# Optimization experiments

Hardware: AMD Instinct MI355X
Metric: run time of the kernel (lower is better)

The kernel has to match this reference:

```python
import math
import jax, jax.numpy as jnp
from jax import lax

D_MODEL = 1024
BATCH = 8
SEQ = 4096
DEPTH = 2

CHUNK = 64
N_META = 16
Q_BLOCK = 128
EPS = 1e-6
N_BRANCH = 4

CONV_W = D_MODEL // 4
CONV_K = 3
MLSTM_HEADS = 4
MLSTM_HEAD_DIM = D_MODEL // 16
MLSTM_W = MLSTM_HEADS * MLSTM_HEAD_DIM
S5_GROUP_CH = 16
S5_W = D_MODEL // 4
S5_GROUPS = S5_W // S5_GROUP_CH
S5_STATE = 64
S5_DT_MIN = 1e-3
S5_DT_MAX = 1e-1
S5_C_SCALE = 0.5
MLA_HEADS = 8
MLA_NOPE = 64
MLA_ROPE = 32
MLA_V = 64
MLA_Q_LORA = 3 * D_MODEL // 8
MLA_KV_LORA = D_MODEL // 4
ROPE_THETA = 10000.0
MLA_W = MLA_HEADS * MLA_V

BRANCH_WIDTHS = (CONV_W, MLSTM_W, S5_W, MLA_W)
D_FF = 4 * D_MODEL

IN_SPLITS = (
    N_BRANCH * D_MODEL,
    CONV_W, CONV_W, CONV_W,
    MLSTM_W, MLSTM_W, MLSTM_W, MLSTM_W,
    MLSTM_HEADS, MLSTM_HEADS,
    S5_W,
    MLA_Q_LORA, MLA_KV_LORA, MLA_ROPE,
)
IN_W = sum(IN_SPLITS)


def rmsnorm(x, g):
    xf = x.astype(jnp.float32)
    var = jnp.mean(xf * xf, axis=-1, keepdims=True)
    return (xf * lax.rsqrt(var + EPS) * g.astype(jnp.float32)).astype(x.dtype)


def split_cols(h):
    parts, start = [], 0
    for w in IN_SPLITS:
        parts.append(h[..., start:start + w])
        start += w
    return parts


def apply_rope(x, cos, sin):
    xf = x.astype(jnp.float32)
    half = xf.shape[-1] // 2
    x1, x2 = xf[..., :half], xf[..., half:]
    return jnp.concatenate([x1 * cos - x2 * sin, x2 * cos + x1 * sin], axis=-1).astype(x.dtype)


def short_conv_mixer(b_gate, c_gate, val, conv_w):
    u = c_gate * val
    y = lax.conv_general_dilated(
        u, conv_w[:, None, :].astype(u.dtype), window_strides=(1,),
        padding=[(CONV_K - 1, 0)], dimension_numbers=("NWC", "WIO", "NWC"),
        feature_group_count=CONV_W)
    return b_gate * y


def mlstm_mixer(q, k, v, o, ig_pre, fg_pre, gate_b, norm_g):
    bsz, L, _ = q.shape
    H, d = MLSTM_HEADS, MLSTM_HEAD_DIM
    n_chunks = L // CHUNK
    f32 = jnp.float32
    qf = q.astype(f32).reshape(bsz, L, H, d)
    kf = k.astype(f32).reshape(bsz, L, H, d) * (d ** -0.5)
    vf = v.astype(f32).reshape(bsz, L, H, d)
    gb = gate_b.astype(f32)
    ig = ig_pre.astype(f32) + gb[:H]
    lf = jax.nn.log_sigmoid(fg_pre.astype(f32) + gb[H:])

    def to_chunks(t):
        return t.reshape(bsz, n_chunks, CHUNK, H, d).transpose(1, 0, 3, 2, 4)

    def gate_chunks(t):
        return t.reshape(bsz, n_chunks, CHUNK, H).transpose(1, 0, 3, 2)

    tril = jnp.tril(jnp.ones((CHUNK, CHUNK), dtype=bool))

    def step(carry, inp):
        C, n, m = carry
        qc, kc, vc, igc, lfc = inp
        b = jnp.cumsum(lfc, axis=-1)
        logw = b[..., :, None] - b[..., None, :] + igc[..., None, :]
        logw = jnp.where(tril, logw, -jnp.inf)
        inter = b + m[..., None]
        m_s = jnp.maximum(inter, jnp.max(logw, axis=-1))
        w_intra = jnp.exp(logw - m_s[..., None])
        w_inter = jnp.exp(inter - m_s)
        s = jnp.einsum("bhsd,bhrd->bhsr", qc, kc) * w_intra
        num = (jnp.einsum("bhsr,bhrd->bhsd", s, vc)
               + w_inter[..., None] * jnp.einsum("bhvk,bhsk->bhsv", C, qc))
        den = jnp.sum(s, axis=-1) + w_inter * jnp.einsum("bhsk,bhk->bhs", qc, n)
        h = num / jnp.maximum(jnp.abs(den), jnp.exp(-m_s))[..., None]
        b_last = b[..., -1]
        g = b_last[..., None] - b + igc
        m_new = jnp.maximum(b_last + m, jnp.max(g, axis=-1))
        wr = jnp.exp(g - m_new[..., None])
        decay = jnp.exp(b_last + m - m_new)
        C_new = decay[..., None, None] * C + jnp.einsum("bhr,bhrv,bhrk->bhvk", wr, vc, kc)
        n_new = decay[..., None] * n + jnp.einsum("bhr,bhrk->bhk", wr, kc)
        return (C_new, n_new, m_new), h

    init = (jnp.zeros((bsz, H, d, d), f32), jnp.zeros((bsz, H, d), f32), jnp.zeros((bsz, H), f32))
    _, hs = lax.scan(step, init, (to_chunks(qf), to_chunks(kf), to_chunks(vf),
                                  gate_chunks(ig), gate_chunks(lf)))
    h = hs.transpose(1, 0, 3, 2, 4).reshape(bsz, L, H, d)
    h = h * jax.nn.sigmoid(o.astype(f32).reshape(bsz, L, H, d))
    h = h * lax.rsqrt(jnp.mean(h * h, axis=-1, keepdims=True) + EPS)
    h = h.reshape(bsz, L, MLSTM_W) * norm_g.astype(f32)
    return h.astype(q.dtype)


def s5_mixer(u, a_re, a_im, log_step, b_re, b_im, c_re, c_im, d_skip, w_glu):
    bsz, L, _ = u.shape
    f32 = jnp.float32
    uf = u.astype(f32)
    a_re, a_im = a_re.astype(f32), a_im.astype(f32)
    b_re, b_im = b_re.astype(f32), b_im.astype(f32)
    dt = jnp.exp(log_step.astype(f32))[:, None]
    mag = jnp.exp(a_re * dt)
    lb_re, lb_im = mag * jnp.cos(a_im * dt), mag * jnp.sin(a_im * dt)
    den = a_re * a_re + a_im * a_im
    xr, xi = lb_re - 1.0, lb_im
    z_re = (xr * a_re + xi * a_im) / den
    z_im = (xi * a_re - xr * a_im) / den
    bb_re = z_re[..., None] * b_re - z_im[..., None] * b_im
    bb_im = z_re[..., None] * b_im + z_im[..., None] * b_re
    ug = uf.reshape(bsz, L, S5_GROUPS, S5_GROUP_CH)
    bu_re = jnp.einsum("blgh,gph->blgp", ug, bb_re)
    bu_im = jnp.einsum("blgh,gph->blgp", ug, bb_im)
    at_re = jnp.broadcast_to(lb_re, bu_re.shape)
    at_im = jnp.broadcast_to(lb_im, bu_im.shape)

    def combine(e1, e2):
        ar1, ai1, br1, bi1 = e1
        ar2, ai2, br2, bi2 = e2
        return (ar2 * ar1 - ai2 * ai1, ar2 * ai1 + ai2 * ar1,
                ar2 * br1 - ai2 * bi1 + br2, ar2 * bi1 + ai2 * br1 + bi2)

    _, _, s_re, s_im = lax.associative_scan(combine, (at_re, at_im, bu_re, bu_im), axis=1)
    y = (jnp.einsum("blgp,ghp->blgh", s_re, c_re.astype(f32))
         - jnp.einsum("blgp,ghp->blgh", s_im, c_im.astype(f32)))
    y = y.reshape(bsz, L, S5_W) + d_skip.astype(f32) * uf
    ag = y @ w_glu.astype(f32)
    out = ag[..., :S5_W] * jax.nn.sigmoid(ag[..., S5_W:])
    return out.astype(u.dtype)


def mla_mixer(cq, ckv, kr, q_norm, kv_norm, w_uq, w_ukv, cos, sin, cid):
    bsz, L, _ = cq.shape
    H = MLA_HEADS
    q = (rmsnorm(cq, q_norm) @ w_uq).reshape(bsz, L, H, MLA_NOPE + MLA_ROPE)
    qn = q[..., :MLA_NOPE]
    qr = apply_rope(q[..., MLA_NOPE:], cos[None, :, None, :], sin[None, :, None, :])
    kv = (rmsnorm(ckv, kv_norm) @ w_ukv).reshape(bsz, L, H, MLA_NOPE + MLA_V)
    kn, v = kv[..., :MLA_NOPE], kv[..., MLA_NOPE:]
    krr = apply_rope(kr, cos[None], sin[None])
    scale = (MLA_NOPE + MLA_ROPE) ** -0.5
    nb = L // Q_BLOCK
    qnb = qn.reshape(bsz, nb, Q_BLOCK, H, MLA_NOPE).transpose(1, 0, 2, 3, 4)
    qrb = qr.reshape(bsz, nb, Q_BLOCK, H, MLA_ROPE).transpose(1, 0, 2, 3, 4)
    cidb = cid.reshape(nb, Q_BLOCK)

    def attend(blk):
        qn_b, qr_b, cq_b = blk
        s = (jnp.einsum("bqhd,bkhd->bhqk", qn_b, kn, preferred_element_type=jnp.float32)
             + jnp.einsum("bqhr,bkr->bhqk", qr_b, krr, preferred_element_type=jnp.float32)) * scale
        mask = cid[None, :] <= cq_b[:, None]
        p = jax.nn.softmax(jnp.where(mask, s, -jnp.inf), axis=-1).astype(v.dtype)
        return jnp.einsum("bhqk,bkhd->bqhd", p, v)

    o = lax.map(attend, (qnb, qrb, cidb))
    return o.transpose(1, 0, 2, 3, 4).reshape(bsz, L, MLA_W)


def hybrid_layer(h, cid, cos, sin, norm_g, w_in, conv_w, gate_b, m_norm, a_re, a_im, log_step,
                 b_re, b_im, c_re, c_im, d_skip, w_glu, q_norm, kv_norm, w_uq, w_ukv,
                 w_branch, w_out, w1, w2):
    bsz, L, D = h.shape
    hn = rmsnorm(h, norm_g[0])
    (gate_pre, cb, cc, cv, mq, mk, mv, mo, mi, mf, su, cq, ckv, kr) = split_cols(hn @ w_in)
    gates = jax.nn.sigmoid(gate_pre).reshape(bsz, L, N_BRANCH, D)
    ys = (short_conv_mixer(cb, cc, cv, conv_w),
          mlstm_mixer(mq, mk, mv, mo, mi, mf, gate_b, m_norm),
          s5_mixer(su, a_re, a_im, log_step, b_re, b_im, c_re, c_im, d_skip, w_glu),
          mla_mixer(cq, ckv, kr, q_norm, kv_norm, w_uq, w_ukv, cos, sin, cid))
    start = 0
    merged = None
    for bi in range(N_BRANCH):
        w = BRANCH_WIDTHS[bi]
        term = gates[:, :, bi] * (ys[bi] @ w_branch[start:start + w])
        start += w
        merged = term if merged is None else merged + term
    h = h + rmsnorm(merged @ w_out, norm_g[1])
    hn = rmsnorm(h, norm_g[2])
    ff = jnp.square(jax.nn.relu(hn @ w1)) @ w2
    return h + rmsnorm(ff, norm_g[3])


def setup_inputs(seed: int = 0) -> dict:
    key = jax.random.key(seed)
    ks = jax.random.split(key, 24)
    f32 = jnp.float32

    def nrm(k, shape, scale):
        return jax.random.normal(k, shape, f32) * scale

    H, G, P, Hg = MLSTM_HEADS, S5_GROUPS, S5_STATE, S5_GROUP_CH
    x = nrm(ks[0], (BATCH, SEQ, D_MODEL), 1.0)
    meta = nrm(ks[1], (N_META, D_MODEL), 1.0)
    norm_gains = 1.0 + nrm(ks[2], (DEPTH, 4, D_MODEL), 0.05)
    w_in = nrm(ks[3], (DEPTH, D_MODEL, IN_W), D_MODEL ** -0.5)
    conv_w = nrm(ks[4], (DEPTH, CONV_K, CONV_W), CONV_K ** -0.5)
    gate_base = jnp.concatenate([jnp.zeros((H,), f32), jnp.linspace(3.0, 6.0, H, dtype=f32)])
    mlstm_gate_b = gate_base + nrm(ks[5], (DEPTH, 2 * H), 0.1)
    mlstm_norm = 1.0 + nrm(ks[6], (DEPTH, MLSTM_W), 0.05)
    s5_a_re = -0.5 + nrm(ks[7], (DEPTH, G, P), 0.01)
    s5_a_im = math.pi * jnp.arange(P, dtype=f32) + nrm(ks[8], (DEPTH, G, P), 0.01)
    s5_log_step = jax.random.uniform(ks[9], (DEPTH, G), f32, math.log(S5_DT_MIN), math.log(S5_DT_MAX))
    s5_b_re = nrm(ks[10], (DEPTH, G, P, Hg), (2 * Hg) ** -0.5)
    s5_b_im = nrm(ks[11], (DEPTH, G, P, Hg), (2 * Hg) ** -0.5)
    s5_c_re = nrm(ks[12], (DEPTH, G, Hg, P), S5_C_SCALE)
    s5_c_im = nrm(ks[13], (DEPTH, G, Hg, P), S5_C_SCALE)
    s5_d = nrm(ks[14], (DEPTH, S5_W), 0.5)
    s5_glu = nrm(ks[15], (DEPTH, S5_W, 2 * S5_W), S5_W ** -0.5)
    mla_q_norm = 1.0 + nrm(ks[16], (DEPTH, MLA_Q_LORA), 0.05)
    mla_kv_norm = 1.0 + nrm(ks[17], (DEPTH, MLA_KV_LORA), 0.05)
    mla_w_uq = nrm(ks[18], (DEPTH, MLA_Q_LORA, MLA_HEADS * (MLA_NOPE + MLA_ROPE)), MLA_Q_LORA ** -0.5)
# ... rest of the reference not shown
```

## Files before the change

kernel.hip:

```cpp
#include <hip/hip_runtime.h>
#include <hip/hip_cooperative_groups.h>
#include <cstdio>
namespace cg = cooperative_groups;

typedef unsigned short u16;
typedef unsigned char u8;
using bf16x8 = __attribute__((ext_vector_type(8))) short;
using s16x4 = __attribute__((ext_vector_type(4))) short;
using f32x4 = __attribute__((ext_vector_type(4))) float;
using f32x16 = __attribute__((ext_vector_type(16))) float;
using u32x4 = __attribute__((ext_vector_type(4))) unsigned;
using u32x2 = __attribute__((ext_vector_type(2))) unsigned;
#define DEVI __device__ __forceinline__

constexpr int DM = 1024, SEQ = 4096, NB = 8, NMETA = 16;
constexpr int MROWS = 33024, NREAL = 32768, METAROW = 32768;
constexpr int NIN = 6912, NREST = 2816, INW = 6824;
constexpr int RC_CB = 0, RC_CC = 256, RC_CV = 512, RC_MQ = 768, RC_MK = 1024, RC_MV = 1280, RC_MO = 1536, RC_SU = 1792,
              RC_CQ = 2048, RC_CKV = 2432, RC_KR = 2688, RC_MI = 2720;
constexpr float EPS = 1e-6f;
constexpr int NCH = 65;

constexpr size_t al256(size_t x) { return (x + 255) & ~(size_t)255; }
constexpr size_t WS_CTL = 0;
// ... 352 lines not shown
      const float lr = mag * cosf(aim * dt), li = mag * sinf(aim * dt);
      { const float den = are * are + aim * aim, xr = lr - 1.f, xi = li;
        __builtin_amdgcn_wave_barrier();
        bw[lane] = (xr * are + xi * aim) / den; bw[64 + lane] = (xi * are - xr * aim) / den;
        __builtin_amdgcn_wave_barrier(); }
      bf16x8 bfr[4], bfi[4];
#pragma unroll
      for (int nt = 0; nt < 4; ++nt) { const int ps = 16 * nt + fr; const float zr = bw[ps], zi = bw[64 + ps];
        u32x4 wr4 = {0, 0, 0, 0}, wi4 = {0, 0, 0, 0};
        if (fq < 2) { const float* br = p.in[I_BRE] + ((size_t)(l * 16 + g) * 64 + ps) * 16 + 8 * fq; const float* bi = p.in[I_BIM] + ((size_t)(l * 16 + g) * 64 + ps) * 16 + 8 * fq;
          const f32x4 r0 = *(const f32x4*)br, r1 = *(const f32x4*)(br + 4), i0 = *(const f32x4*)bi, i1 = *(const f32x4*)(bi + 4);
          wr4[0] = cvtpk(zr * r0[0] - zi * i0[0], zr * r0[1] - zi * i0[1]); wr4[1] = cvtpk(zr * r0[2] - zi * i0[2], zr * r0[3] - zi * i0[3]);
          wr4[2] = cvtpk(zr * r1[0] - zi * i1[0], zr * r1[1] - zi * i1[1]); wr4[3] = cvtpk(zr * r1[2] - zi * i1[2], zr * r1[3] - zi * i1[3]);
          wi4[0] = cvtpk(zr * i0[0] + zi * r0[0], zr * i0[1] + zi * r0[1]); wi4[1] = cvtpk(zr * i0[2] + zi * r0[2], zr * i0[3] + zi * r0[3]);
          wi4[2] = cvtpk(zr * i1[0] + zi * r1[0], zr * i1[1] + zi * r1[1]); wi4[3] = cvtpk(zr * i1[2] + zi * r1[2], zr * i1[3] + zi * r1[3]); }
        bfr[nt] = __builtin_bit_cast(bf16x8, wr4); bfi[nt] = __builtin_bit_cast(bf16x8, wi4); }
      float sr = 0.f, si = 0.f;
      for (int sb = 0; sb < len; sb += 16) {
        u32x4 au = {0, 0, 0, 0}; if (fq < 2) au = *(const u32x4*)(ulb + (sb + fr) * 256 + g * 16 + 8 * fq);
        const bf16x8 af = __builtin_bit_cast(bf16x8, au);
        __builtin_amdgcn_wave_barrier();
#pragma unroll
        for (int nt = 0; nt < 4; ++nt) { const f32x4 z4 = {0.f, 0.f, 0.f, 0.f};
          const f32x4 dr = __builtin_amdgcn_mfma_f32_16x16x32_bf16(af, bfr[nt], z4, 0, 0, 0), di = __builtin_amdgcn_mfma_f32_16x16x32_bf16(af, bfi[nt], z4, 0, 0, 0);
#pragma unroll
          for (int r = 0; r < 4; ++r) { bw[(4 * fq + r) * 132 + 16 * nt + fr] = dr[r]; bw[(4 * fq + r) * 132 + 64 + 16 * nt + fr] = di[r]; } }
        __builtin_amdgcn_wave_barrier();
        for (int tt = 0; tt < 16; ++tt) { const float bur = bw[tt * 132 + lane], bui = bw[tt * 132 + 64 + lane];
          float nr = lr * sr - li * si + bur, ni = lr * si + li * sr + bui; sr = nr; si = ni; }
      }
      float* o = send + ((size_t)(c == 0 ? NB * NCH : b * NCH + c) * 16 + g) * 128; o[lane] = sr; o[64 + lane] = si; }
  }
}
DEVI void s5_scan(PRef p, int l, int blk0) { const int TX = opaque_tid(); unsigned char* const wsb = opq(p.ws);
  float* send = (float*)(wsb + WS_S5);
  const int lane = TX & 63, gw = ((int)blockIdx.x - blk0) * 8 + (TX >> 6);
  if (gw < 0 || gw >= NB * 16) return;
  const int b = gw >> 4, g = gw & 15;
  const float are = p.in[I_ARE][(l * 16 + g) * 64 + lane], aim = p.in[I_AIM][(l * 16 + g) * 64 + lane];
  const float dt = expf(p.in[I_LSTEP][l * 16 + g]); const float mag = expf(are * dt);
  float l16r = mag * cosf(aim * dt), l16i = mag * sinf(aim * dt);
  for (int i = 0; i < 4; ++i) { float a = l16r * l16r - l16i * l16i, bb = l16r * l16i; l16r = a; l16i = bb + bb; }
  float l64r = l16r, l64i = l16i; for (int i = 0; i < 2; ++i) { float a = l64r * l64r - l64i * l64i, bb = l64r * l64i; l64r = a; l64i = bb + bb; }
  float sr = 0.f, si = 0.f;
  for (int c0 = 0; c0 < NCH; c0 += 5) {
    float er[5], ei[5];
    for (int i = 0; i < 5; ++i) { const float* e = send + ((size_t)((c0 + i) == 0 ? NB * NCH : b * NCH + c0 + i) * 16 + g) * 128; er[i] = e[lane]; ei[i] = e[64 + lane]; }
    for (int i = 0; i < 5; ++i) { float* e = send + ((size_t)(b * NCH + c0 + i) * 16 + g) * 128; e[lane] = sr; e[64 + lane] = si;
      const float pr = (c0 + i) == 0 ? l16r : l64r, pi = (c0 + i) == 0 ? l16i : l64i;
      const float nr = pr * sr - pi * si + er[i], ni = pr * si + pi * sr + ei[i]; sr = nr; si = ni; }
  }
}
DEVI void s5_passB_item(PRef p, int l, int b, int c, unsigned char* lds) { const int TX = opaque_tid(); unsigned char* const wsb = opq(p.ws);
  constexpr int UP = 264;
  u16* ulb = (u16*)lds;
  unsigned* sst = (unsigned*)(lds + 33792);
  float* buL = (float*)(lds + 33792 + 34816);
  const float* send = (const float*)(wsb + WS_S5); u16* rest = (u16*)(wsb + WS_REST);
  const int wave = TX >> 6, lane = TX & 63, fr = lane & 15, fq = lane >> 4;
  int row0, len; chunk_rows(b, c, row0, len);
  __syncthreads();
  for (int i = TX; i < 64 * 32; i += 512) { int r = i >> 5, c8 = (i & 31) * 8;
    u32x4 v = {0, 0, 0, 0}; if (r < len) v = *(const u32x4*)(rest + (size_t)(row0 + r) * NREST + RC_SU + c8);
    *(u32x4*)(ulb + r * UP + c8) = v; }
  __syncthreads();
  unsigned* sw = sst + wave * 16 * 68; float* bw = buL + wave * 16 * 132;
  for (int gi = 0; gi < 2; ++gi) { const int g = wave * 2 + gi;
    const float are = p.in[I_ARE][(l * 16 + g) * 64 + lane], aim = p.in[I_AIM][(l * 16 + g) * 64 + lane];
    const float dt = expf(p.in[I_LSTEP][l * 16 + g]); const float mag = expf(are * dt);
    const float lr = mag * cosf(aim * dt), li = mag * sinf(aim * dt);
    { const float den = are * are + aim * aim, xr = lr - 1.f, xi = li;
      __builtin_amdgcn_wave_barrier();
      bw[lane] = (xr * are + xi * aim) / den; bw[64 + lane] = (xi * are - xr * aim) / den;
      __builtin_amdgcn_wave_barrier(); }
    bf16x8 bfr[4], bfi[4];
#pragma unroll
    for (int nt = 0; nt < 4; ++nt) { const int ps = 16 * nt + fr; const float zr = bw[ps], zi = bw[64 + ps];
      u32x4 wr4 = {0, 0, 0, 0}, wi4 = {0, 0, 0, 0};
      if (fq < 2) { const float* br = p.in[I_BRE] + ((size_t)(l * 16 + g) * 64 + ps) * 16 + 8 * fq; const float* bi = p.in[I_BIM] + ((size_t)(l * 16 + g) * 64 + ps) * 16 + 8 * fq;
        const f32x4 r0 = *(const f32x4*)br, r1 = *(const f32x4*)(br + 4), i0 = *(const f32x4*)bi, i1 = *(const f32x4*)(bi + 4);
        wr4[0] = cvtpk(zr * r0[0] - zi * i0[0], zr * r0[1] - zi * i0[1]); wr4[1] = cvtpk(zr * r0[2] - zi * i0[2], zr * r0[3] - zi * i0[3]);
        wr4[2] = cvtpk(zr * r1[0] - zi * i1[0], zr * r1[1] - zi * i1[1]); wr4[3] = cvtpk(zr * r1[2] - zi * i1[2], zr * r1[3] - zi * i1[3]);
        wi4[0] = cvtpk(zr * i0[0] + zi * r0[0], zr * i0[1] + zi * r0[1]); wi4[1] = cvtpk(zr * i0[2] + zi * r0[2], zr * i0[3] + zi * r0[3]);
        wi4[2] = cvtpk(zr * i1[0] + zi * r1[0], zr * i1[1] + zi * r1[1]); wi4[3] = cvtpk(zr * i1[2] + zi * r1[2], zr * i1[3] + zi * r1[3]); }
      bfr[nt] = __builtin_bit_cast(bf16x8, wr4); bfi[nt] = __builtin_bit_cast(bf16x8, wi4); }
    const float* e0 = send + ((size_t)(b * NCH + c) * 16 + g) * 128; float sr = e0[lane], si = e0[64 + lane];
    bf16x8 cf[4];
    for (int ks = 0; ks < 4; ++ks) { const int p0 = (32 * ks + 8 * fq) >> 1;
      const f32x4 cr = *(const f32x4*)(p.in[I_CRE] + ((size_t)(l * 16 + g) * 16 + fr) * 64 + p0), ci = *(const f32x4*)(p.in[I_CIM] + ((size_t)(l * 16 + g) * 16 + fr) * 64 + p0);
      u32x4 t4; for (int j = 0; j < 4; ++j) t4[j] = cvtpk(cr[j], -ci[j]);
      cf[ks] = __builtin_bit_cast(bf16x8, t4); }
    const float dsk = p.in[I_SD][l * 256 + g * 16 + fr];
    for (int sb = 0; sb < len; sb += 16) {
      u32x4 au = {0, 0, 0, 0}; if (fq < 2) au = *(const u32x4*)(ulb + (sb + fr) * UP + g * 16 + 8 * fq);
      const bf16x8 af = __builtin_bit_cast(bf16x8, au);
      __builtin_amdgcn_wave_barrier();
#pragma unroll
      for (int nt = 0; nt < 4; ++nt) { const f32x4 z4 = {0.f, 0.f, 0.f, 0.f};
        const f32x4 dr = __builtin_amdgcn_mfma_f32_16x16x32_bf16(af, bfr[nt], z4, 0, 0, 0), di = __builtin_amdgcn_mfma_f32_16x16x32_bf16(af, bfi[nt], z4, 0, 0, 0);
#pragma unroll
        for (int r = 0; r < 4; ++r) { bw[(4 * fq + r) * 132 + 16 * nt + fr] = dr[r]; bw[(4 * fq + r) * 132 + 64 + 16 * nt + fr] = di[r]; } }
      __builtin_amdgcn_wave_barrier();
      for (int tt = 0; tt < 16; ++tt) { const float bur = bw[tt * 132 + lane], bui = bw[tt * 132 + 64 + lane];
        float nr = lr * sr - li * si + bur, ni = lr * si + li * sr + bui; sr = nr; si = ni;
        sw[tt * 68 + lane] = cvtpk(sr, si); }
      __builtin_amdgcn_wave_barrier();
      f32x4 d = {0.f, 0.f, 0.f, 0.f};
      for (int ks = 0; ks < 4; ++ks) { bf16x8 a = *(const bf16x8*)(sw + fr * 68 + 16 * ks + 4 * fq); d = __builtin_amdgcn_mfma_f32_16x16x32_bf16(a, cf[ks], d, 0, 0, 0); }
      for (int r = 0; r < 4; ++r) { const int t = sb + 4 * fq + r; u16* up = ulb + t * UP + g * 16 + fr; const float u = b2f(*up);
        *up = f2b(d[r] + dsk * u); }
    }
  }
  __syncthreads();
  { const u16* Wg = (const u16*)(wsb + WS_W + W_GLU);
    const int cb = 32 * wave;
    f32x4 acc[4][4];
#pragma unroll
    for (int mt = 0; mt < 4; ++mt)
#pragma unroll
      for (int nt = 0; nt < 4; ++nt) acc[mt][nt] = (f32x4){0.f, 0.f, 0.f, 0.f};
    const u16* wrow[4];
#pragma unroll
    for (int nt = 0; nt < 4; ++nt) { const int ch = cb + 16 * (nt & 1) + fr; wrow[nt] = Wg + (size_t)((ch >> 7) * 256 + (ch & 127) + (nt >= 2 ? 128 : 0)) * 256 + 8 * fq; }
#pragma unroll 2
    for (int ks = 0; ks < 8; ++ks) {
      bf16x8 bfr4[4], afr[4];
#pragma unroll
      for (int nt = 0; nt < 4; ++nt) bfr4[nt] = *(const bf16x8*)(wrow[nt] + 32 * ks);
#pragma unroll
      for (int mt = 0; mt < 4; ++mt) afr[mt] = *(const bf16x8*)(ulb + (16 * mt + fr) * UP + 32 * ks + 8 * fq);
#pragma unroll
      for (int mt = 0; mt < 4; ++mt)
#pragma unroll
        for (int nt = 0; nt < 4; ++nt) acc[mt][nt] = __builtin_amdgcn_mfma_f32_16x16x32_bf16(afr[mt], bfr4[nt], acc[mt][nt], 0, 0, 0);
    }
#pragma unroll
    for (int mt = 0; mt < 4; ++mt)
#pragma unroll
      for (int j = 0; j < 2; ++j)
#pragma unroll
        for (int r = 0; r < 4; ++r) { const int t = 16 * mt + 4 * fq + r;
          if (t < len) rest[(size_t)(row0 + t) * NREST + RC_SU + cb + 16 * j + fr] = f2b(acc[mt][j][r] * sigm(acc[mt][2 + j][r])); }
  }
}

constexpr int MP = 72;
DEVI void mlstm_item(PRef p, int l, int b, int h, unsigned char* lds) { const int TX = opaque_tid(); unsigned char* const wsb = opq(p.ws);
  u16* Qs = (u16*)lds; u16* Ks = Qs + 64 * MP; u16* KTs = Ks + 64 * MP; u16* VTs = KTs + 64 * MP; u16* Cs = VTs + 80 * MP; u16* Ps = Cs + 80 * MP; u16* Os = Ps + 64 * MP;
  float* Hs = (float*)(Os + 64 * MP);
  float* sa = Hs + 64 * 65; float* sM = sa + 64; float* swi = sM + 64; float* sem = swi + 64; float* sden = sem + 64; float* swr = sden + 64; float* sdec = swr + 64; u16* VTw = (u16*)(sdec + 64);
  u16* rest = (u16*)(wsb + WS_REST); const float* gp = (const float*)(wsb + WS_GP);
  const int tid = TX, wave = tid >> 6, lane = tid & 63, fr = lane & 15, fq = lane >> 4;
  const float gbi = p.in[I_GATEB][l * 8 + h], gbf = p.in[I_GATEB][l * 8 + 4 + h];
  const int mt = wave >> 1, nh = wave & 1;
  __syncthreads();
  for (int i = tid; i < 80 * MP; i += 512) { Cs[i] = 0; int r = i / MP; VTs[i] = (r == 64) ? (u16)0x3F80 : (u16)0; }
  __syncthreads();
  f32x4 cst[3]; for (int i = 0; i < 3; ++i) cst[i] = (f32x4){0.f, 0.f, 0.f, 0.f};
  float m_prev = 0.f;
  const int lr = tid >> 3, c8 = (tid & 7) * 8;
  u32x4 qn = {0, 0, 0, 0}, kn = qn, vn = qn, on = qn; float gin = 0.f, gfn = 0.f;
  { int row0, len; chunk_rows(b, 0, row0, len);
    if (lr < len) { const u16* rp = rest + (size_t)(row0 + lr) * NREST + h * 64 + c8;
      qn = *(const u32x4*)(rp + RC_MQ); kn = *(const u32x4*)(rp + RC_MK); vn = *(const u32x4*)(rp + RC_MV); on = *(const u32x4*)(rp + RC_MO); }
    if (wave == 0 && lane < len) { const float* g8 = gp + (size_t)(row0 + lane) * 8; gin = g8[h]; gfn = g8[4 + h]; } }
  for (int c = 0; c < NCH; ++c) {
    int row0, len; chunk_rows(b, c, row0, len);
    const float gic = gin, gfc = gfn;
    { u32x4 q = qn, k = kn, v = vn, o = on;
      if (c + 1 < NCH) { int r1, l1; chunk_rows(b, c + 1, r1, l1); qn = (u32x4){0, 0, 0, 0}; kn = qn; vn = qn; on = qn;
        if (lr < l1) { const u16* rp = rest + (size_t)(r1 + lr) * NREST + h * 64 + c8;
          qn = *(const u32x4*)(rp + RC_MQ); kn = *(const u32x4*)(rp + RC_MK); vn = *(const u32x4*)(rp + RC_MV); on = *(const u32x4*)(rp + RC_MO); }
        if (wave == 0 && lane < l1) { const float* g8 = gp + (size_t)(r1 + lane) * 8; gin = g8[h]; gfn = g8[4 + h]; } }
      for (int j = 0; j < 4; ++j) k[j] = pack2(blo(k[j]) * 0.125f, bhi(k[j]) * 0.125f);
      *(u32x4*)(Qs + lr * MP + c8) = q; *(u32x4*)(Ks + lr * MP + c8) = k; *(u32x4*)(Os + lr * MP + c8) = o;
      for (int j = 0; j < 4; ++j) { KTs[(c8 + 2 * j) * MP + lr] = (u16)(k[j] & 0xffff); KTs[(c8 + 2 * j + 1) * MP + lr] = (u16)(k[j] >> 16);
        VTs[(c8 + 2 * j) * MP + lr] = (u16)(v[j] & 0xffff); VTs[(c8 + 2 * j + 1) * MP + lr] = (u16)(v[j] >> 16); } }
    if (wave == 0) {
      float ig = -INFINITY, lf = 0.f;
      if (lane < len) { ig = gic + gbi; float x = gfc + gbf; lf = fminf(x, 0.f) - __logf(1.f + __expf(-fabsf(x))); }
      float bc = lf; for (int o = 1; o < 64; o <<= 1) { float t = __shfl_up(bc, o); if (lane >= o) bc += t; }
      float a = ig - bc;
      float pm = a; for (int o = 1; o < 64; o <<= 1) { float t = __shfl_up(pm, o); if (lane >= o) pm = fmaxf(pm, t); }
      float M = fmaxf(m_prev, pm);
      float Mlast = __shfl(M, 63), blast = __shfl(bc, 63);
      sa[lane] = a; sM[lane] = M; swi[lane] = __expf(m_prev - M); sem[lane] = __expf(-(bc + M)); swr[lane] = __expf(a - Mlast);
      if (lane == 0) sdec[0] = __expf(m_prev - Mlast);
      m_prev = blast + Mlast;
    }
    __syncthreads();
    {
      for (int i = tid; i < 80 * 8; i += 512) { const int v = i >> 3, r8 = (i & 7) * 8; u32x4 x = *(const u32x4*)(VTs + v * MP + r8); u32x4 o;
        for (int j = 0; j < 4; ++j) o[j] = cvtpk(blo(x[j]) * swr[r8 + 2 * j], bhi(x[j]) * swr[r8 + 2 * j + 1]);
        *(u32x4*)(VTw + v * MP + r8) = o; } }
    for (int ni = 0; ni < 2; ++ni) { const int nt = nh * 2 + ni; f32x4 s = {0.f, 0.f, 0.f, 0.f};
// ... 135 lines not shown
  __syncthreads();
  { float hv[8]; float ss = 0.f; for (int j = 0; j < 8; ++j) { hv[j] = Hs[lr * 65 + c8 + j]; ss += hv[j] * hv[j]; }
    ss += __shfl_xor(ss, 1); ss += __shfl_xor(ss, 2); ss += __shfl_xor(ss, 4);
    const float r = rsqrtf(ss * (1.f / 64.f) + EPS); const float* ng = p.in[I_MNORM] + l * 256 + h * 64 + c8;
    if (lr < len) { u32x4 o; for (int j = 0; j < 4; ++j) o[j] = pack2(hv[2 * j] * r * ng[2 * j], hv[2 * j + 1] * r * ng[2 * j + 1]);
      *(u32x4*)(rest + (size_t)(row0 + lr) * NREST + RC_CC + h * 64 + c8) = o; } }
}

constexpr int KP = 104, VP = 72;
DEVI void attn_item(PRef p, int b, int hh, int qb, bool meta, unsigned char* lds) { const int TX = opaque_tid(); unsigned char* const wsb = opq(p.ws);
  u16* Kl = (u16*)lds;
  u16* Vl = Kl + 2 * 64 * KP;
  const u16* Q = (const u16*)(wsb + WS_Q); const u16* KN = (const u16*)(wsb + WS_KN); const u16* KR = (const u16*)(wsb + WS_KR); const u16* VT = (const u16*)(wsb + WS_VT);
  u16* rest = (u16*)(wsb + WS_REST);
  const int tid = TX, wave = tid >> 6, lane = tid & 63, r31 = lane & 31, h2 = lane >> 5;
  const int ntile = meta ? 1 : 4 * qb + 5;
  const int mychunk = meta ? (wave == 0 ? 0 : -1) : 4 * qb + 1 + (wave >> 1);
  const int qrow = meta ? METAROW + r31 : b * SEQ + qb * 256 + wave * 32 + r31;
  bf16x8 qf[6];
  for (int ks = 0; ks < 6; ++ks) qf[ks] = *(const bf16x8*)(Q + (size_t)qrow * 768 + hh * 96 + 16 * ks + 8 * h2);
  f32x16 o0, o1; for (int i = 0; i < 16; ++i) { o0[i] = 0.f; o1[i] = 0.f; }
  float mrun = 0.f, lsum = 0.f;
  u32x4 kreg0, kreg1, vreg;
  auto gload = [&](int j) {
    const int krow0 = j == 0 ? METAROW : b * SEQ + (j - 1) * 64;
    { int i = tid; int r = i / 12, c = i % 12; kreg0 = c < 8 ? *(const u32x4*)(KN + (size_t)(krow0 + r) * 512 + hh * 64 + c * 8) : *(const u32x4*)(KR + (size_t)(krow0 + r) * 32 + (c - 8) * 8); }
    if (tid < 256) { int i = tid + 512; int r = i / 12, c = i % 12; kreg1 = c < 8 ? *(const u32x4*)(KN + (size_t)(krow0 + r) * 512 + hh * 64 + c * 8) : *(const u32x4*)(KR + (size_t)(krow0 + r) * 32 + (c - 8) * 8); }
    { int v = tid >> 3, c = tid & 7; vreg = *(const u32x4*)(VT + (size_t)(hh * 64 + v) * MROWS + krow0 + c * 8); }
  };
  auto lstore = [&](int buf) {
    u16* kl = Kl + buf * 64 * KP; u16* vl = Vl + buf * 64 * VP;
    { int i = tid; int r = i / 12, c = i % 12; *(u32x4*)(kl + r * KP + c * 8) = kreg0; }
    if (tid < 256) { int i = tid + 512; int r = i / 12, c = i % 12; *(u32x4*)(kl + r * KP + c * 8) = kreg1; }
    { int v = tid >> 3, c = tid & 7; *(u32x4*)(vl + v * VP + c * 8) = vreg; }
  };
  __syncthreads();
  gload(0); lstore(0);
  for (int j = 0; j < ntile; ++j) {
    __syncthreads();
    if (j + 1 < ntile) gload(j + 1);
    if (j <= mychunk) {
      const u16* kl = Kl + (j & 1) * 64 * KP; const u16* vl = Vl + (j & 1) * 64 * VP;
      const float ninit = (j == 0) ? 0.f : -mrun;
      f32x16 s0, s1; for (int i = 0; i < 16; ++i) { s0[i] = ninit; s1[i] = ninit; }
      for (int ks = 0; ks < 6; ++ks) {
        bf16x8 k0 = *(const bf16x8*)(kl + r31 * KP + 16 * ks + 8 * h2); bf16x8 k1 = *(const bf16x8*)(kl + (32 + r31) * KP + 16 * ks + 8 * h2);
        s0 = __builtin_amdgcn_mfma_f32_32x32x16_bf16(k0, qf[ks], s0, 0, 0, 0); s1 = __builtin_amdgcn_mfma_f32_32x32x16_bf16(k1, qf[ks], s1, 0, 0, 0);
      }
      if (j == 0) { for (int i = 8; i < 16; ++i) s0[i] = -INFINITY; for (int i = 0; i < 16; ++i) s1[i] = -INFINITY; }
      float mx = s0[0]; for (int i = 1; i < 16; ++i) mx = fmaxf(mx, s0[i]); for (int i = 0; i < 16; ++i) mx = fmaxf(mx, s1[i]);
      mx = fmaxf(mx, __shfl_xor(mx, 32));
      const float d = (j == 0) ? mx : fmaxf(mx, 0.f);
      float ps = 0.f;
      if (__any(d != 0.f)) {
        const float alpha = (j == 0) ? 1.f : __builtin_amdgcn_exp2f(-d);
        for (int i = 0; i < 16; ++i) { s0[i] = __builtin_amdgcn_exp2f(s0[i] - d); ps += s0[i]; s1[i] = __builtin_amdgcn_exp2f(s1[i] - d); ps += s1[i]; }
        lsum = lsum * alpha + ps;
        for (int i = 0; i < 16; ++i) { o0[i] *= alpha; o1[i] *= alpha; }
        mrun = (j == 0) ? d : mrun + d;
      } else {
        for (int i = 0; i < 16; ++i) { s0[i] = __builtin_amdgcn_exp2f(s0[i]); ps += s0[i]; s1[i] = __builtin_amdgcn_exp2f(s1[i]); ps += s1[i]; }
        lsum += ps;
      }
      for (int kt = 0; kt < 2; ++kt) for (int s = 0; s < 2; ++s) {
        u32x4 pp; for (int jj = 0; jj < 4; ++jj) pp[jj] = kt == 0 ? cvtpk_v(s0[8 * s + 2 * jj], s0[8 * s + 2 * jj + 1]) : cvtpk_v(s1[8 * s + 2 * jj], s1[8 * s + 2 * jj + 1]);
        bf16x8 pb = __builtin_bit_cast(bf16x8, pp);
        const int key0 = 32 * kt + 16 * s + 4 * h2;
        u32x2 a0 = *(const u32x2*)(vl + r31 * VP + key0), a1 = *(const u32x2*)(vl + r31 * VP + key0 + 8);
        u32x2 c0 = *(const u32x2*)(vl + (32 + r31) * VP + key0), c1 = *(const u32x2*)(vl + (32 + r31) * VP + key0 + 8);
        u32x4 va = {a0[0], a0[1], a1[0], a1[1]}, vc = {c0[0], c0[1], c1[0], c1[1]};
        o0 = __builtin_amdgcn_mfma_f32_32x32x16_bf16(__builtin_bit_cast(bf16x8, va), pb, o0, 0, 0, 0);
        o1 = __builtin_amdgcn_mfma_f32_32x32x16_bf16(__builtin_bit_cast(bf16x8, vc), pb, o1, 0, 0, 0);
      }
    }
    if (j + 1 < ntile) lstore((j + 1) & 1);
  }
  if (mychunk >= 0) {
    lsum += __shfl_xor(lsum, 32);
    const float inv = __builtin_amdgcn_rcpf(lsum);
    u16* orow = rest + (size_t)qrow * NREST + RC_CQ + hh * 64;
    for (int g = 0; g < 4; ++g) { const int v0 = 8 * g + 4 * h2;
      u32x2 w0; w0[0] = cvtpk_v(o0[4 * g] * inv, o0[4 * g + 1] * inv); w0[1] = cvtpk_v(o0[4 * g + 2] * inv, o0[4 * g + 3] * inv); *(u32x2*)(orow + v0) = w0;
      u32x2 w1; w1[0] = cvtpk_v(o1[4 * g] * inv, o1[4 * g + 1] * inv); w1[1] = cvtpk_v(o1[4 * g + 2] * inv, o1[4 * g + 3] * inv); *(u32x2*)(orow + 32 + v0) = w1; }
  }
}

template <class Epi>
DEVI void thin_gemm(unsigned char* lds, const Gemm g, int nN, const Epi& E, int wg0 = 0) { const int TX = opaque_tid();
  const int wid = __builtin_amdgcn_readfirstlane(TX >> 6), lane = TX & 63, fr = lane & 15, fq = lane >> 4;
  int K = g.K; asm volatile("" : "+s"(K));
  f32x4* P = (f32x4*)lds;
  for (int un = (int)((blockIdx.x + gridDim.x - wg0) % gridDim.x); un < nN * 4; un += gridDim.x) {
    const int pn = un >> 2, wc = un & 3;
    f32x4 pacc[4];
#pragma unroll
    for (int t = 0; t < 4; ++t) pacc[t] = (f32x4){0.f, 0.f, 0.f, 0.f};
    const u16* ap = g.A + (size_t)(METAROW + fr) * g.lda + fq * 8;
    const u16* bp = g.Bt + (size_t)(pn * 256 + wc * 32) * g.ldb + fq * 8;
    const unsigned o0 = (unsigned)(perm32(fr) * g.ldb), o1 = (unsigned)(perm32(16 + fr) * g.ldb);
#pragma unroll 4
    for (int k = wid * 32; k < K; k += 256) {
      const bf16x8 a = *(const bf16x8*)(ap + k);
      bf16x8 bv[4];
#pragma unroll
      for (int t = 0; t < 4; ++t) { const int bj = t >> 1, n = t & 1; bv[t] = *(const bf16x8*)(bp + (size_t)(bj * 128) * g.ldb + (n ? o1 : o0) + k); }
#pragma unroll
      for (int t = 0; t < 4; ++t) pacc[t] = __builtin_amdgcn_mfma_f32_16x16x32_bf16(bv[t], a, pacc[t], 0, 0, 0);
    }
    __syncthreads();
#pragma unroll
    for (int t = 0; t < 4; ++t) P[(wid * 4 + t) * 64 + lane] = pacc[t];
    __syncthreads();
    if (wid == 0) {
      f32x4 acc[2][2][4][2];
#pragma unroll
      for (int bj = 0; bj < 2; ++bj)
#pragma unroll
        for (int n = 0; n < 2; ++n) { f32x4 sum = {0.f, 0.f, 0.f, 0.f};
#pragma unroll
          for (int w = 0; w < 8; ++w) sum += P[(w * 4 + bj * 2 + n) * 64 + lane];
          acc[0][bj][0][n] = sum; }
      Unit u; u.pm = 128; u.pn = pn;
      E.template run<true>(acc, u, 0, wc, fr, fq);
    }
    __syncthreads();
// ... 33 lines not shown
    for (int ai = 0; ai < NA; ++ai) {
      float ssv[NMM];
#pragma unroll
      for (int m = 0; m < NMM; ++m) { const int row = u.pm * 256 + ai * 128 + wr * 64 + m * 16 + fr; const float* sp = ssq + (size_t)row * 20;
        const f32x4 s0 = *(const f32x4*)sp, s1 = *(const f32x4*)(sp + 4), s2 = *(const f32x4*)(sp + 8);
        ssv[m] = (s0[0] + s0[1] + s0[2] + s0[3]) + (s1[0] + s1[1] + s1[2] + s1[3]) + (s2[0] + s2[1] + s2[2] + s2[3]); }
#pragma unroll
      for (int m = 0; m < NMM; ++m) { const int row = u.pm * 256 + ai * 128 + wr * 64 + m * 16 + fr;
        const float sc = rsqrtf(ssv[m] * (1.f / 384.f) + EPS) * QS; const int pos = row_pos(row);
#pragma unroll
        for (int bj = 0; bj < 2; ++bj) { const int cb = u.pn * 256 + bj * 128 + wc * 32, col0 = cb + 8 * fq;
          float x[8];
#pragma unroll
          for (int e = 0; e < 4; ++e) { x[e] = acc[ai][bj][m][0][e] * sc; x[4 + e] = acc[ai][bj][m][1][e] * sc; }
          if ((cb % 96) == 64) {
#pragma unroll
            for (int e = 0; e < 8; ++e) { const float other = __shfl_xor(x[e], 32); const int i = 8 * (fq & 1) + e;
              const float c = rope[(pos * 16 + i) * 2], s = rope[(pos * 16 + i) * 2 + 1];
              x[e] = fq < 2 ? x[e] * c - other * s : x[e] * c + other * s; } }
          u32x4 o;
#pragma unroll
          for (int e = 0; e < 4; ++e) o[e] = cvtpk_e(x[2 * e], x[2 * e + 1]);
          *(u32x4*)(Q + (size_t)row * 768 + col0) = o; }
        __builtin_amdgcn_sched_barrier(0); }
    }
  }
};
struct EpiKV {
  const float* ssq; u16* KN; u16* VT;
  DEVI void operator()(AccRef acc, const Unit& u, int wr, int wc, int fr, int fq) const { run<false>(acc, u, wr, wc, fr, fq); }
  template <bool THIN> DEVI void run(AccRef acc, const Unit& u, int wr, int wc, int fr, int fq) const {
    constexpr int NA = THIN ? 1 : 2, NMM = THIN ? 1 : 4;
#pragma unroll
    for (int ai = 0; ai < NA; ++ai) {
      float ssv[NMM];
#pragma unroll
      for (int m = 0; m < NMM; ++m) { const int row = u.pm * 256 + ai * 128 + wr * 64 + m * 16 + fr; const float* sp = ssq + (size_t)row * 20 + 12;
        const f32x4 s0 = *(const f32x4*)sp, s1 = *(const f32x4*)(sp + 4);
        ssv[m] = (s0[0] + s0[1] + s0[2] + s0[3]) + (s1[0] + s1[1] + s1[2] + s1[3]); }
#pragma unroll
      for (int m = 0; m < NMM; ++m) { const int row = u.pm * 256 + ai * 128 + wr * 64 + m * 16 + fr;
        const float sc = rsqrtf(ssv[m] * (1.f / 256.f) + EPS);
#pragma unroll
        for (int bj = 0; bj < 2; ++bj) { const int col0 = u.pn * 256 + bj * 128 + wc * 32 + 8 * fq, hd = col0 >> 7, d0 = col0 & 127;
          float x[8];
#pragma unroll
          for (int e = 0; e < 4; ++e) { x[e] = acc[ai][bj][m][0][e] * sc; x[4 + e] = acc[ai][bj][m][1][e] * sc; }
          if (d0 < 64) { u32x4 o;
#pragma unroll
            for (int e = 0; e < 4; ++e) o[e] = cvtpk_e(x[2 * e], x[2 * e + 1]);
            *(u32x4*)(KN + (size_t)row * 512 + hd * 64 + d0) = o; }
          else {
#pragma unroll
            for (int e = 0; e < 8; ++e) VT[(size_t)(hd * 64 + d0 - 64 + e) * MROWS + row] = (u16)cvtpk_e(x[e], x[e]); } }
        __builtin_amdgcn_sched_barrier(0); }
    }
  }
};
struct EpiGlu {
  u16* rest;
  DEVI void operator()(AccRef acc, const Unit& u, int wr, int wc, int fr, int fq) const { run<false>(acc, u, wr, wc, fr, fq); }
  template <bool THIN> DEVI void run(AccRef acc, const Unit& u, int wr, int wc, int fr, int fq) const {
    EPI_ROWS({ float x[8]; _Pragma("unroll") for (int e = 0; e < 4; ++e) { x[e] = acc[ai][0][m][0][e] * sigm(acc[ai][1][m][0][e]); x[4 + e] = acc[ai][0][m][1][e] * sigm(acc[ai][1][m][1][e]); }
      u32x4 o; _Pragma("unroll") for (int e = 0; e < 4; ++e) o[e] = cvtpk_e(x[2 * e], x[2 * e + 1]);
      *(u32x4*)(rest + (size_t)row * NREST + RC_SU + u.pn * 128 + wc * 32 + 8 * fq) = o; })
  }
};
struct EpiMerge {
  const u8* gates; u16* mg; int bi;
  DEVI void operator()(AccRef acc, const Unit& u, int wr, int wc, int fr, int fq) const { run<false>(acc, u, wr, wc, fr, fq); }
  template <bool THIN> DEVI void run(AccRef acc, const Unit& u, int wr, int wc, int fr, int fq) const {
    constexpr int NA = THIN ? 1 : 2, NMM = THIN ? 1 : 4;
    u32x2 gb[NA][NMM][2];
#pragma unroll
    for (int ai = 0; ai < NA; ++ai)
#pragma unroll
      for (int m = 0; m < NMM; ++m)
#pragma unroll
        for (int bj = 0; bj < 2; ++bj) { const int row = u.pm * 256 + ai * 128 + wr * 64 + m * 16 + fr, col0 = u.pn * 256 + bj * 128 + wc * 32 + 8 * fq;
          gb[ai][m][bj] = *(const u32x2*)(gates + (size_t)row * 4096 + bi * 1024 + col0); }
#pragma unroll
    for (int ai = 0; ai < NA; ++ai) {
      u32x4 old[NMM][2];
#pragma unroll
      for (int m = 0; m < NMM; ++m)
#pragma unroll
        for (int bj = 0; bj < 2; ++bj) { const int row = u.pm * 256 + ai * 128 + wr * 64 + m * 16 + fr, col0 = u.pn * 256 + bj * 128 + wc * 32 + 8 * fq;
          old[m][bj] = bi ? *(const u32x4*)(mg + (size_t)row * 1024 + col0) : (u32x4){0, 0, 0, 0}; }
#pragma unroll
      for (int m = 0; m < NMM; ++m)
#pragma unroll
        for (int bj = 0; bj < 2; ++bj) { const int row = u.pm * 256 + ai * 128 + wr * 64 + m * 16 + fr, col0 = u.pn * 256 + bj * 128 + wc * 32 + 8 * fq;
          float x[8];
#pragma unroll
          for (int e = 0; e < 8; ++e) { const float g = (float)((gb[ai][m][bj][e >> 2] >> (8 * (e & 3))) & 255u) * (1.f / 255.f); x[e] = g * (e < 4 ? acc[ai][bj][m][0][e] : acc[ai][bj][m][1][e - 4]); }
#pragma unroll
          for (int e = 0; e < 4; ++e) { x[2 * e] += blo(old[m][bj][e]); x[2 * e + 1] += bhi(old[m][bj][e]); }
          u32x4 o;
#pragma unroll
          for (int e = 0; e < 4; ++e) o[e] = cvtpk_e(x[2 * e], x[2 * e + 1]);
          *(u32x4*)(mg + (size_t)row * 1024 + col0) = o; }
    }
  }
};
template <int MODE> struct EpiPlain {
  const float* rs; u16* out; int ldo;
  DEVI void operator()(AccRef acc, const Unit& u, int wr, int wc, int fr, int fq) const { run<false>(acc, u, wr, wc, fr, fq); }
// ... 110 lines not shown
      __builtin_amdgcn_fence(__ATOMIC_ACQUIRE, "agent");
      asm volatile("s_waitcnt vmcnt(0)" ::: "memory");
    }
  }
  __syncthreads();
}

#ifndef PHM
#define PHM 0xFFFF
#endif
__global__ void __launch_bounds__(512, 2) mega(Params p_unused) {
#define p (*kparams())
  extern __shared__ __attribute__((aligned(16))) unsigned char lds[];
  cg::grid_group grid = cg::this_grid();
  unsigned* ctl = (unsigned*)(p.ws + WS_CTL);
  __shared__ uint4 s_misc;
  if (threadIdx.x == 0) s_misc = make_uint4(0u, 0u, 0u, 0u);
  __syncthreads();
  XcdBarrier xbar = xcd_barrier_post(ctl, (volatile __attribute__((address_space(3))) unsigned*)&s_misc);
  u16* W = (u16*)(p.ws + WS_W);
  if (PHM & 1) { prep_layer(p, 0, (float*)lds);
  phase0_act(p); }
  if (p.ws == nullptr) grid.sync();
  xcd_barrier(xbar);
  for (int l = 0; l < 2; ++l) {
    if (PHM & 2) phase_inproj(p, lds);
    xcd_barrier(xbar);
    if (PHM & 4) { phase_upq(p, lds);
    phase_upkv(p, lds); }
    if (PHM & 8) phase_conv(p, l);
    if (PHM & 16) s5_passA(p, l, lds);
    xcd_barrier(xbar);
    if (blockIdx.x < 32) mlstm_item(p, l, blockIdx.x >> 2, blockIdx.x & 3, lds);
    else if (blockIdx.x < 48) {
      s5_scan(p, l, 32);
      __threadfence(); __syncthreads();
      if (threadIdx.x == 0) __hip_atomic_fetch_add(ctl + 24 + l, 1u, __ATOMIC_RELEASE, __HIP_MEMORY_SCOPE_AGENT);
    }
    for (;;) {
      __syncthreads();
      if (threadIdx.x == 0) s_misc.z = atomicAdd(ctl + 16 + l, 1u);
      __syncthreads();
      int it = (int)s_misc.z;
      if (it >= 1032 + 513) break;
      if (it < 1024) { const int qb = 15 - it / 64, bh = it % 64; attn_item(p, bh >> 3, bh & 7, qb, false, lds); }
      else if (it < 1032) attn_item(p, 0, it - 1024, 0, true, lds);
      else { const int k = it - 1032;
        if (threadIdx.x == 0) { unsigned spins = 0; while (__hip_atomic_load(ctl + 24 + l, __ATOMIC_RELAXED, __HIP_MEMORY_SCOPE_AGENT) < 16u && ++spins < (1u << 22)) __builtin_amdgcn_s_sleep(2); }
        __syncthreads(); __builtin_amdgcn_fence(__ATOMIC_ACQUIRE, "agent");
        if (k == 0) s5_passB_item(p, l, 0, 0, lds); else s5_passB_item(p, l, (k - 1) >> 6, 1 + ((k - 1) & 63), lds); }
    }
    xcd_barrier(xbar);
    const bool meta_live = (l == 0);
    if (PHM & 512) phase_merge(p, lds, meta_live);
    xcd_barrier(xbar);
    if (PHM & 1024) phase_gemm_plain<0>(p, lds, (const u16*)(p.ws + WS_MERGED), 1024, W + W_OUT / 2, 1024, 1024, (u16*)(p.ws + WS_YOUT), 1024, meta_live);
    xcd_barrier(xbar);
    row_pass(p, (const u16*)(p.ws + WS_YOUT), l == 0 ? p.in[I_X] : p.out, p.in[I_NG] + (size_t)(l * 4 + 1) * DM, false);
    xcd_barrier(xbar);
    if (PHM & 4096) phase_gemm_plain<1>(p, lds, (const u16*)(p.ws + WS_HB), 1024, W + W_1 / 2, 1024, 4096, (u16*)(p.ws + WS_FF1), 4096, meta_live);
    xcd_barrier(xbar);
    if (PHM & 8192) phase_gemm_plain<0>(p, lds, (const u16*)(p.ws + WS_FF1), 4096, W + W_2 / 2, 4096, 1024, (u16*)(p.ws + WS_MERGED), 1024, meta_live);
    xcd_barrier(xbar);
    row_pass(p, (const u16*)(p.ws + WS_MERGED), p.out, p.in[I_NG] + (size_t)(l * 4 + 3) * DM, l == 1);
    if ((PHM & 1) && l == 0) prep_layer(p, 1, (float*)lds);
    xcd_barrier(xbar);
  }
}

#undef p
extern "C" void kernel_launch(void* const* d_in, const int* in_sizes, int n_in, void* d_out, int out_size, void* d_ws, size_t ws_size, hipStream_t stream) {
  static int grid = 0;
  if (grid == 0) {
    if (ws_size < WS_END) { fprintf(stderr, "workspace too small: %zu < %zu\n", ws_size, (size_t)WS_END); grid = -1; return; }
    int dev = 0, cus = 0, per_cu = 0;
    (void)hipGetDevice(&dev);
    (void)hipDeviceGetAttribute(&cus, hipDeviceAttributeMultiprocessorCount, dev);
    (void)hipFuncSetAttribute((const void*)mega, hipFuncAttributeMaxDynamicSharedMemorySize, LDS_BYTES);
    (void)hipOccupancyMaxActiveBlocksPerMultiprocessor(&per_cu, (const void*)mega, 512, LDS_BYTES);
    if (per_cu < 1) per_cu = 1;
    grid = cus * 1;
    (void)hipGetLastError();
  }
  if (grid < 0) return;
  (void)hipMemsetAsync((char*)d_ws + WS_CTL, 0, 32768, stream);
  Params p{};
  for (int i = 0; i < 24; ++i) p.in[i] = (const float*)d_in[i];
  p.out = (float*)d_out; p.ws = (unsigned char*)d_ws;
  void* args[] = {&p};
  hipError_t e = hipLaunchCooperativeKernel((const void*)mega, dim3(grid), dim3(512), args, LDS_BYTES, stream);
  if (e != hipSuccess) fprintf(stderr, "cooperative launch failed: %s (grid %d)\n", hipGetErrorString(e), grid);
}
```

Before: 4.175 ms.

## Unfuse S5 GLU into separate phase, relax softmax rescale, permute V layout

Result: no change. 4.121 ms (-1.3%).

```diff
diff --git a/kernel.hip b/kernel.hip
--- a/kernel.hip
+++ b/kernel.hip
@@ -428,17 +428,16 @@
   }
 }
 DEVI void s5_passB_item(PRef p, int l, int b, int c, unsigned char* lds) { const int TX = opaque_tid(); unsigned char* const wsb = opq(p.ws);
-  constexpr int UP = 264;
   u16* ulb = (u16*)lds;
-  unsigned* sst = (unsigned*)(lds + 33792);
-  float* buL = (float*)(lds + 33792 + 34816);
+  unsigned* sst = (unsigned*)(lds + 32768);
+  float* buL = (float*)(lds + 32768 + 34816);
   const float* send = (const float*)(wsb + WS_S5); u16* rest = (u16*)(wsb + WS_REST);
   const int wave = TX >> 6, lane = TX & 63, fr = lane & 15, fq = lane >> 4;
   int row0, len; chunk_rows(b, c, row0, len);
   __syncthreads();
   for (int i = TX; i < 64 * 32; i += 512) { int r = i >> 5, c8 = (i & 31) * 8;
     u32x4 v = {0, 0, 0, 0}; if (r < len) v = *(const u32x4*)(rest + (size_t)(row0 + r) * NREST + RC_SU + c8);
-    *(u32x4*)(ulb + r * UP + c8) = v; }
+    *(u32x4*)(ulb + r * 256 + c8) = v; }
   __syncthreads();
   unsigned* sw = sst + wave * 16 * 68; float* bw = buL + wave * 16 * 132;
   for (int gi = 0; gi < 2; ++gi) { const int g = wave * 2 + gi;
@@ -468,7 +467,7 @@
       cf[ks] = __builtin_bit_cast(bf16x8, t4); }
     const float dsk = p.in[I_SD][l * 256 + g * 16 + fr];
     for (int sb = 0; sb < len; sb += 16) {
-      u32x4 au = {0, 0, 0, 0}; if (fq < 2) au = *(const u32x4*)(ulb + (sb + fr) * UP + g * 16 + 8 * fq);
+      u32x4 au = {0, 0, 0, 0}; if (fq < 2) au = *(const u32x4*)(ulb + (sb + fr) * 256 + g * 16 + 8 * fq);
       const bf16x8 af = __builtin_bit_cast(bf16x8, au);
       __builtin_amdgcn_wave_barrier();
 #pragma unroll
@@ -483,40 +482,9 @@
       __builtin_amdgcn_wave_barrier();
       f32x4 d = {0.f, 0.f, 0.f, 0.f};
       for (int ks = 0; ks < 4; ++ks) { bf16x8 a = *(const bf16x8*)(sw + fr * 68 + 16 * ks + 4 * fq); d = __builtin_amdgcn_mfma_f32_16x16x32_bf16(a, cf[ks], d, 0, 0, 0); }
-      for (int r = 0; r < 4; ++r) { const int t = sb + 4 * fq + r; u16* up = ulb + t * UP + g * 16 + fr; const float u = b2f(*up);
-        *up = f2b(d[r] + dsk * u); }
-    }
-  }
-  __syncthreads();
-  { const u16* Wg = (const u16*)(wsb + WS_W + W_GLU);
-    const int cb = 32 * wave;
-    f32x4 acc[4][4];
-#pragma unroll
-    for (int mt = 0; mt < 4; ++mt)
-#pragma unroll
-      for (int nt = 0; nt < 4; ++nt) acc[mt][nt] = (f32x4){0.f, 0.f, 0.f, 0.f};
-    const u16* wrow[4];
-#pragma unroll
-    for (int nt = 0; nt < 4; ++nt) { const int ch = cb + 16 * (nt & 1) + fr; wrow[nt] = Wg + (size_t)((ch >> 7) * 256 + (ch & 127) + (nt >= 2 ? 128 : 0)) * 256 + 8 * fq; }
-#pragma unroll 2
-    for (int ks = 0; ks < 8; ++ks) {
-      bf16x8 bfr4[4], afr[4];
-#pragma unroll
-      for (int nt = 0; nt < 4; ++nt) bfr4[nt] = *(const bf16x8*)(wrow[nt] + 32 * ks);
-#pragma unroll
-      for (int mt = 0; mt < 4; ++mt) afr[mt] = *(const bf16x8*)(ulb + (16 * mt + fr) * UP + 32 * ks + 8 * fq);
-#pragma unroll
-      for (int mt = 0; mt < 4; ++mt)
-#pragma unroll
-        for (int nt = 0; nt < 4; ++nt) acc[mt][nt] = __builtin_amdgcn_mfma_f32_16x16x32_bf16(afr[mt], bfr4[nt], acc[mt][nt], 0, 0, 0);
-    }
-#pragma unroll
-    for (int mt = 0; mt < 4; ++mt)
-#pragma unroll
-      for (int j = 0; j < 2; ++j)
-#pragma unroll
-        for (int r = 0; r < 4; ++r) { const int t = 16 * mt + 4 * fq + r;
-          if (t < len) rest[(size_t)(row0 + t) * NREST + RC_SU + cb + 16 * j + fr] = f2b(acc[mt][j][r] * sigm(acc[mt][2 + j][r])); }
+      for (int r = 0; r < 4; ++r) { const int t = sb + 4 * fq + r; const float u = b2f(ulb[t * 256 + g * 16 + fr]);
+        rest[(size_t)(row0 + t) * NREST + RC_CV + g * 16 + fr] = f2b(d[r] + dsk * u); }
+    }
   }
 }
 
@@ -758,7 +726,7 @@
       mx = fmaxf(mx, __shfl_xor(mx, 32));
       const float d = (j == 0) ? mx : fmaxf(mx, 0.f);
       float ps = 0.f;
-      if (__any(d != 0.f)) {
+      if (j == 0 || __any(d > 8.f)) {
         const float alpha = (j == 0) ? 1.f : __builtin_amdgcn_exp2f(-d);
         for (int i = 0; i < 16; ++i) { s0[i] = __builtin_amdgcn_exp2f(s0[i] - d); ps += s0[i]; s1[i] = __builtin_amdgcn_exp2f(s1[i] - d); ps += s1[i]; }
         lsum = lsum * alpha + ps;
@@ -771,12 +739,10 @@
       for (int kt = 0; kt < 2; ++kt) for (int s = 0; s < 2; ++s) {
         u32x4 pp; for (int jj = 0; jj < 4; ++jj) pp[jj] = kt == 0 ? cvtpk_v(s0[8 * s + 2 * jj], s0[8 * s + 2 * jj + 1]) : cvtpk_v(s1[8 * s + 2 * jj], s1[8 * s + 2 * jj + 1]);
         bf16x8 pb = __builtin_bit_cast(bf16x8, pp);
-        const int key0 = 32 * kt + 16 * s + 4 * h2;
-        u32x2 a0 = *(const u32x2*)(vl + r31 * VP + key0), a1 = *(const u32x2*)(vl + r31 * VP + key0 + 8);
-        u32x2 c0 = *(const u32x2*)(vl + (32 + r31) * VP + key0), c1 = *(const u32x2*)(vl + (32 + r31) * VP + key0 + 8);
-        u32x4 va = {a0[0], a0[1], a1[0], a1[1]}, vc = {c0[0], c0[1], c1[0], c1[1]};
-        o0 = __builtin_amdgcn_mfma_f32_32x32x16_bf16(__builtin_bit_cast(bf16x8, va), pb, o0, 0, 0, 0);
-        o1 = __builtin_amdgcn_mfma_f32_32x32x16_bf16(__builtin_bit_cast(bf16x8, vc), pb, o1, 0, 0, 0);
+        const int key0 = 32 * kt + 16 * s + 8 * h2;
+        const bf16x8 va = *(const bf16x8*)(vl + r31 * VP + key0), vc = *(const bf16x8*)(vl + (32 + r31) * VP + key0);
+        o0 = __builtin_amdgcn_mfma_f32_32x32x16_bf16(va, pb, o0, 0, 0, 0);
+        o1 = __builtin_amdgcn_mfma_f32_32x32x16_bf16(vc, pb, o1, 0, 0, 0);
       }
     }
     if (j + 1 < ntile) lstore((j + 1) & 1);
@@ -916,7 +882,7 @@
             *(u32x4*)(KN + (size_t)row * 512 + hd * 64 + d0) = o; }
           else {
 #pragma unroll
-            for (int e = 0; e < 8; ++e) VT[(size_t)(hd * 64 + d0 - 64 + e) * MROWS + row] = (u16)cvtpk_e(x[e], x[e]); } }
+            for (int e = 0; e < 8; ++e) VT[(size_t)(hd * 64 + d0 - 64 + e) * MROWS + ((row & ~12) | ((row & 4) << 1) | ((row & 8) >> 1))] = (u16)cvtpk_e(x[e], x[e]); } }
         __builtin_amdgcn_sched_barrier(0); }
     }
   }
@@ -1133,6 +1099,8 @@
     }
     xcd_barrier(xbar);
     const bool meta_live = (l == 0);
+    if (PHM & 256) phase_glu(p, lds, meta_live);
+    xcd_barrier(xbar);
     if (PHM & 512) phase_merge(p, lds, meta_live);
     xcd_barrier(xbar);
     if (PHM & 1024) phase_gemm_plain<0>(p, lds, (const u16*)(p.ws + WS_MERGED), 1024, W + W_OUT / 2, 1024, 1024, (u16*)(p.ws + WS_YOUT), 1024, meta_live);
```
